# Optimization experiments

Measured on AMD Instinct MI355X. Metric: run time of the kernel, lower is better.

The kernel has to match this reference:

```python
import jax
import jax.numpy as jnp
from jax import lax
import numpy as np

D_MODEL = 1024
BATCH = 32
SEQ = 2048
DEPTH = 1

CTX_LEN = 256
GRID_W = 64
N_SUBLAYERS = 3
D_FF = 2816
FFN_HALF = 0.5
GLA_HEADS = 4
GLA_DK = 64
GLA_DV = 128
GLA_GATE_RANK = 16
GLA_GATE_NORMALIZER = 16.0
HGRN_HEADS = 4
HGRN_DK = 128
HGRN_DV = 128
GLA_QK = GLA_HEADS * GLA_DK
GLA_V = GLA_HEADS * GLA_DV
HGRN_K = HGRN_HEADS * HGRN_DK
HGRN_V = HGRN_HEADS * HGRN_DV
MIX_WIDTH = GLA_V + HGRN_V
IN_SPLITS = (GLA_QK, GLA_QK, GLA_V, GLA_V, GLA_GATE_RANK, GLA_GATE_RANK, HGRN_K, HGRN_K, HGRN_K, HGRN_V, HGRN_V)
IN_WIDTH = sum(IN_SPLITS)
CHUNK = 32
LN_EPS = 1e-5
NORM_EPS = 1e-6
POS_THETA = 10000.0
DN_ALPHA = (2.0 * DEPTH) ** 0.25
DN_BETA = (8.0 * DEPTH) ** -0.25


def layer_norm(x, gain=None, bias=None):
    xf = x.astype(jnp.float32)
    mu = jnp.mean(xf, axis=-1, keepdims=True)
    var = jnp.mean(jnp.square(xf - mu), axis=-1, keepdims=True)
    y = (xf - mu) * lax.rsqrt(var + LN_EPS)
    if gain is not None:
        y = y * gain.astype(jnp.float32) + bias.astype(jnp.float32)
    return y.astype(x.dtype)


def modulate(x, m, i):
    return layer_norm(x) * (1.0 + m[:, 3 * i][:, None, :]) + m[:, 3 * i + 1][:, None, :]


def residual_post_norm(x, y, gate, weight, gain, bias):
    return layer_norm(DN_ALPHA * x + weight * gate[:, None, :] * y, gain, bias)


def swiglu(h, w_in, w_out):
    gate, up = jnp.split(h @ w_in, 2, axis=-1)
    return (jax.nn.silu(gate) * up) @ w_out


def sincos_2d(rows, width, dim):
    r = jnp.repeat(jnp.arange(rows), width)
    col = jnp.tile(jnp.arange(width), rows)
    quarter = dim // 4
    omega = 1.0 / POS_THETA ** (jnp.arange(quarter, dtype=jnp.float32) / quarter)

    def emb(p):
        a = p.astype(jnp.float32)[:, None] * omega[None, :]
        return jnp.concatenate([jnp.sin(a), jnp.cos(a)], axis=-1)

    return jnp.concatenate([emb(r), emb(col)], axis=-1)


def to_heads(a, n_heads):
    b, t, _ = a.shape
    return a.reshape(b, t, n_heads, -1).transpose(0, 2, 1, 3)


def from_heads(a):
    b, h, t, d = a.shape
    return a.transpose(0, 2, 1, 3).reshape(b, t, h * d)


def chunk_gated_linear_attention(q, k, v, log_f, s0):
    bsz, nh, t, _ = q.shape
    dv = v.shape[-1]
    n_chunks = t // CHUNK

    def split(a):
        return a.astype(jnp.float32).reshape(bsz, nh, n_chunks, CHUNK, a.shape[-1]).transpose(2, 0, 1, 3, 4)

    lower_tri = jnp.tril(jnp.ones((CHUNK, CHUNK), dtype=bool))

    def step(s, blk):
        qb, kb, vb, gb = blk
        b = jnp.cumsum(gb, axis=-2)
        b_last = b[..., -1:, :]
        q_dec = qb * jnp.exp(b)
        k_inv = kb * jnp.exp(-b)
        k_tail = kb * jnp.exp(b_last - b)
        att = jnp.where(lower_tri, jnp.einsum("bhik,bhjk->bhij", q_dec, k_inv), 0.0)
        o = jnp.einsum("bhij,bhjv->bhiv", att, vb) + jnp.einsum("bhik,bhkv->bhiv", q_dec, s)
        s_new = jnp.swapaxes(jnp.exp(b_last), -1, -2) * s + jnp.einsum("bhjk,bhjv->bhkv", k_tail, vb)
        return s_new, o

    s_final, o = lax.scan(step, s0.astype(jnp.float32), (split(q), split(k), split(v), split(log_f)))
    return o.transpose(1, 2, 0, 3, 4).reshape(bsz, nh, t, dv), s_final


def bidirectional_scan(lat, ctx):
    q, k_f, k_b, v, g_f, g_b = lat
    qc, kc_f, kc_b, vc, gc_f, gc_b = ctx

    def flip(a):
        return jnp.flip(a, axis=2)

    zero = jnp.zeros(qc.shape[:2] + (qc.shape[-1], vc.shape[-1]), jnp.float32)
    oc_f, sc_f = chunk_gated_linear_attention(qc, kc_f, vc, gc_f, zero)
    oc_b, sc_b = chunk_gated_linear_attention(flip(qc), flip(kc_b), flip(vc), flip(gc_b), zero)
    o_f, _ = chunk_gated_linear_attention(q, k_f, v, g_f, sc_f)
    o_b, _ = chunk_gated_linear_attention(flip(q), flip(k_b), flip(v), flip(g_b), sc_b)
    return o_f + flip(o_b), oc_f + flip(oc_b)


def mixer_features(h, w_in, a2_f, a2_b, a_bias_f, a_bias_b, lb_f, lb_b):
    split_points = np.cumsum(IN_SPLITS)[:-1].tolist()
    (g_q, g_k, g_v, g_gate, g_lr_f, g_lr_b, r_q, r_f_f, r_f_b, r_i, r_gate) = jnp.split(h @ w_in, split_points, axis=-1)

    def gla_log_decay(lr, a2, bias):
        return to_heads(jax.nn.log_sigmoid((lr @ a2 + bias).astype(jnp.float32)) / GLA_GATE_NORMALIZER, GLA_HEADS)

    def hgrn_forget(z, lb):
        f = lb + (1.0 - lb) * jax.nn.sigmoid(z.astype(jnp.float32))
        return to_heads(jnp.log(f), HGRN_HEADS), to_heads(1.0 - f, HGRN_HEADS)

    k_gla = to_heads(g_k, GLA_HEADS)
    gla = (to_heads(g_q * GLA_DK ** -0.5, GLA_HEADS), k_gla, k_gla, to_heads(g_v, GLA_HEADS),
           gla_log_decay(g_lr_f, a2_f, a_bias_f), gla_log_decay(g_lr_b, a2_b, a_bias_b))
    logf_f, k_f = hgrn_forget(r_f_f, lb_f)
    logf_b, k_b = hgrn_forget(r_f_b, lb_b)
    hgrn = (to_heads(jax.nn.silu(r_q) * HGRN_DK ** -0.5, HGRN_HEADS), k_f, k_b, to_heads(r_i, HGRN_HEADS), logf_f, logf_b)
    return gla, hgrn, g_gate, r_gate


def gated_head_norm(o, gain, gate):
    o = o * lax.rsqrt(jnp.mean(jnp.square(o), axis=-1, keepdims=True) + NORM_EPS) * gain.astype(jnp.float32)
    return from_heads(o) * jax.nn.silu(gate.astype(jnp.float32))


def token_mixer(h, hc, with_ctx_output, w_in, a2_f, a2_b, a_bias_f, a_bias_b, lb_f, lb_b, gla_gain, hgrn_gain, w_out):
    gla, hgrn, gla_gate, hgrn_gate = mixer_features(h, w_in, a2_f, a2_b, a_bias_f, a_bias_b, lb_f, lb_b)
    gla_c, hgrn_c, gla_gate_c, hgrn_gate_c = mixer_features(hc, w_in, a2_f, a2_b, a_bias_f, a_bias_b, lb_f, lb_b)
    o_gla, oc_gla = bidirectional_scan(gla, gla_c)
    o_hgrn, oc_hgrn = bidirectional_scan(hgrn, hgrn_c)

    def project(o1, g1, o2, g2):
        merged = jnp.concatenate([gated_head_norm(o1, gla_gain, g1), gated_head_norm(o2, hgrn_gain, g2)], axis=-1)
        return merged.astype(w_out.dtype) @ w_out

    y = project(o_gla, gla_gate, o_hgrn, hgrn_gate)
    yc = project(oc_gla, gla_gate_c, oc_hgrn, hgrn_gate_c) if with_ctx_output else None
    return y, yc


def trunk_layer(x, xc, m, mc, update_ctx, ln_gain, ln_bias, ffn1_w_in, ffn1_w_out, w_mix_in,
                a2_f, a2_b, a_bias_f, a_bias_b, lb_f, lb_b, gla_gain, hgrn_gain, w_mix_out, ffn2_w_in, ffn2_w_out):
    x = residual_post_norm(x, swiglu(modulate(x, m, 0), ffn1_w_in, ffn1_w_out), m[:, 2], FFN_HALF, ln_gain[0], ln_bias[0])
    xc = residual_post_norm(xc, swiglu(modulate(xc, mc, 0), ffn1_w_in, ffn1_w_out), mc[:, 2], FFN_HALF, ln_gain[0], ln_bias[0])
    y, yc = token_mixer(modulate(x, m, 1), modulate(xc, mc, 1), update_ctx, w_mix_in, a2_f, a2_b, a_bias_f, a_bias_b,
                        lb_f, lb_b, gla_gain, hgrn_gain, w_mix_out)
    x = residual_post_norm(x, y, m[:, 5], 1.0, ln_gain[1], ln_bias[1])
    x = residual_post_norm(x, swiglu(modulate(x, m, 2), ffn2_w_in, ffn2_w_out), m[:, 8], FFN_HALF, ln_gain[2], ln_bias[2])
    if update_ctx:
        xc = residual_post_norm(xc, yc, mc[:, 5], 1.0, ln_gain[1], ln_bias[1])
        xc = residual_post_norm(xc, swiglu(modulate(xc, mc, 2), ffn2_w_in, ffn2_w_out), mc[:, 8], FFN_HALF, ln_gain[2], ln_bias[2])
    return x, xc


def setup_inputs(seed: int = 0) -> dict:
    key = jax.random.key(seed)
    ks = jax.random.split(key, 24)
    f32 = jnp.float32

    def w(k, shape, fan_in, scale=1.0):
        return jax.random.normal(k, shape, f32) * (scale * fan_in ** -0.5)

    def noise(k, shape, scale):
        return jax.random.normal(k, shape, f32) * scale

    n_mod = 3 * N_SUBLAYERS
    return {
        "x": jax.random.normal(ks[0], (BATCH, SEQ, D_MODEL), f32),
        "c": jax.random.normal(ks[1], (BATCH, D_MODEL), f32),
        "ctx": jax.random.normal(ks[2], (BATCH, CTX_LEN, D_MODEL), f32),
        "c_ctx": jax.random.normal(ks[3], (D_MODEL,), f32),
        "w_ada": w(ks[4], (DEPTH, D_MODEL, n_mod * D_MODEL), D_MODEL, 0.5),
        "b_ada": noise(ks[5], (DEPTH, n_mod * D_MODEL), 0.02),
        "ln_gain": 1.0 + noise(ks[6], (DEPTH, N_SUBLAYERS, D_MODEL), 0.05),
        "ln_bias": noise(ks[7], (DEPTH, N_SUBLAYERS, D_MODEL), 0.02),
        "ffn1_w_in": w(ks[8], (DEPTH, D_MODEL, 2 * D_FF), D_MODEL),
        "ffn1_w_out": w(ks[9], (DEPTH, D_FF, D_MODEL), D_FF, DN_BETA),
        "w_mix_in": w(ks[10], (DEPTH, D_MODEL, IN_WIDTH), D_MODEL),
        "gla_a2_fwd": w(ks[11], (DEPTH, GLA_GATE_RANK, GLA_QK), GLA_GATE_RANK),
        "gla_a2_bwd": w(ks[12], (DEPTH, GLA_GATE_RANK, GLA_QK), GLA_GATE_RANK),
        "gla_a_bias_fwd": noise(ks[13], (DEPTH, GLA_QK), 0.1),
        "gla_a_bias_bwd": noise(ks[14], (DEPTH, GLA_QK), 0.1),
        "hgrn_lb_logits": noise(ks[15], (2, DEPTH + 1, HGRN_K), 0.1),
        "gla_norm_gain": 1.0 + noise(ks[16], (DEPTH, GLA_DV), 0.05),
        "hgrn_norm_gain": 1.0 + noise(ks[17], (DEPTH, HGRN_DV), 0.05),
        "w_mix_out": w(ks[18], (DEPTH, MIX_WIDTH, D_MODEL), MIX_WIDTH, DN_BETA),
        "ffn2_w_in": w(ks[19], (DEPTH, D_MODEL, 2 * D_FF), D_MODEL),
        "ffn2_w_out": w(ks[20], (DEPTH, D_FF, D_MODEL), D_FF, DN_BETA),
    }


def reference(x, c, ctx, c_ctx, w_ada, b_ada, ln_gain, ln_bias, ffn1_w_in, ffn1_w_out, w_mix_in,
              gla_a2_fwd, gla_a2_bwd, gla_a_bias_fwd, gla_a_bias_bwd, hgrn_lb_logits,
              gla_norm_gain, hgrn_norm_gain, w_mix_out, ffn2_w_in, ffn2_w_out):
    bsz, n_tok, d = x.shape
    rows = n_tok // GRID_W
    x = x + sincos_2d(rows, GRID_W, d).astype(x.dtype)[None]
    xc = ctx
    lb = jnp.cumsum(jax.nn.softmax(hgrn_lb_logits.astype(jnp.float32), axis=1), axis=1)
    n_mod = 3 * N_SUBLAYERS
    for l in range(DEPTH):
        m = (jax.nn.silu(c) @ w_ada[l] + b_ada[l]).reshape(bsz, n_mod, d)
        mc = (jax.nn.silu(c_ctx) @ w_ada[l] + b_ada[l]).reshape(1, n_mod, d)
        x, xc = trunk_layer(x, xc, m, mc, l < DEPTH - 1, ln_gain[l], ln_bias[l], ffn1_w_in[l], ffn1_w_out[l], w_mix_in[l],
                            gla_a2_fwd[l], gla_a2_bwd[l], gla_a_bias_fwd[l], gla_a_bias_bwd[l], lb[0, l], lb[1, l],
                            gla_norm_gain[l], hgrn_norm_gain[l], w_mix_out[l], ffn2_w_in[l], ffn2_w_out[l])
    return x
```

## Files before the change

kernel.hip:

```cpp
#include <hip/hip_runtime.h>
#include <hip/hip_cooperative_groups.h>
#include <cstdio>
#include <cstdint>
namespace cg = cooperative_groups;
namespace pg8 {
#define PG8_LAS __attribute__((address_space(3)))
typedef unsigned short bf16_t;
typedef short bf16x8 __attribute__((ext_vector_type(8)));
typedef float f32x4 __attribute__((ext_vector_type(4)));
typedef unsigned u32x4 __attribute__((ext_vector_type(4)));
constexpr int BM = 256, BK = 64, HALF = 128, HTB = HALF * BK * 2  , STAGE_BYTES = 8 * HTB, NXCD = 8, WGM = 8;

__host__ __device__ __forceinline__ int lds_byte(int r, int c) { const int st = (r >> 4) * 2 + (c >> 5), rr = r & 15, cc = c & 31, ob = rr * 64 + cc * 2; return st * 1024 + (ob ^ (((ob >> 9) & 1) << 5)); }
__host__ __device__ __forceinline__ void stage_rc(int b, int& R, int& C) { const int st = b / 1024, sb = b % 1024, swz = sb ^ (((sb >> 9) & 1) << 5); R = (st >> 1) * 16 + swz / 64; C = (st & 1) * 32 + (swz % 64) / 2; }
__host__ __device__ __forceinline__ int perm32(int rho) { const int n = rho >> 4, i = rho & 15; return 8 * (i >> 2) + 4 * n + (i & 3); }

struct Unit { int pm, pn; };
struct Gemm { const bf16_t* A; const bf16_t* Bt; int M, N, K; };

struct StaticOrder {
    int nM, nN, nwg, G, c;
    __host__ __device__ void init(int M, int N, int G_, int c_) { nM = M / BM; nN = N / BM; nwg = nM * nN; G = G_; c = c_; }
    __host__ __device__ bool next(int i, Unit& u) const {
        const long L = (long)i * G + c; if (L >= nwg) return false;
// ... 186 lines not shown
            const char* a1 = cA + (size_t)(t + 1) * kstep;
            const char* a2 = last ? nA : cA + (size_t)(t + 2) * kstep; const char* b2 = last ? nB : cB + (size_t)(t + 2) * kstep;
            const char* a3 = a2 + kstep; const char* b3 = b2 + kstep;
            if (last && has_next) S.a_ready(nxt);
            if constexpr (SP2) {
            PG8_LDB(B0, 0, 0); PG8_LDB(B1, 0, 1); PG8_SCHED; PG8_LDA(At, 0, 0); PG8_STAGE(PG8_SA(1, 1), a1 + hstep, voffA);
            PG8_WAIT_V(8); PG8_WAIT_L(0); PG8_BAR; PG8_MMA(0, 0, At, B0); PG8_MMA(0, 1, At, B1); PG8_BAR; PG8_SCHED;
            PG8_LDA(At, 0, 1); PG8_STAGE(PG8_SB(0, 0), b2, voffB); PG8_STAGE(PG8_SB(0, 1), b2 + hstep, voffB); PG8_STAGE(PG8_SA(0, 0), a2, voffA);
            PG8_WAIT_V(8); PG8_WAIT_L(0); PG8_BAR; PG8_MMA(1, 0, At, B0); PG8_MMA(1, 1, At, B1); PG8_BAR; PG8_SCHED;
            PG8_LDB(B0, 1, 0); PG8_LDB(B1, 1, 1); PG8_SCHED; PG8_LDA(At, 1, 0); PG8_STAGE(PG8_SA(0, 1), a2 + hstep, voffA);
            PG8_WAIT_V(8); PG8_WAIT_L(0); PG8_BAR; PG8_MMA(0, 0, At, B0); PG8_MMA(0, 1, At, B1); PG8_BAR; PG8_SCHED;
            PG8_LDA(At, 1, 1); PG8_STAGE(PG8_SB(1, 0), b3, voffB); PG8_STAGE(PG8_SB(1, 1), b3 + hstep, voffB); PG8_STAGE(PG8_SA(1, 0), a3, voffA);
            PG8_WAIT_V(8); PG8_WAIT_L(0); PG8_BAR; PG8_MMA(1, 0, At, B0); PG8_MMA(1, 1, At, B1); PG8_BAR; PG8_SCHED;
            } else {
            PG8_LDB(B0, 0, 0); PG8_SCHED; PG8_LDA(At, 0, 0); PG8_STAGE(PG8_SA(1, 1), a1 + hstep, voffA);
            PG8_WAIT_L(8); PG8_BAR; PG8_WAIT_L(0); PG8_MMA(0, 0, At, B0); PG8_BAR; PG8_SCHED;
            PG8_LDB(B1, 0, 1); PG8_STAGE(PG8_SB(0, 0), b2, voffB);
            PG8_BAR; PG8_WAIT_L(0); PG8_MMA(0, 1, At, B1); PG8_BAR;
            PG8_LDA(At, 0, 1); PG8_STAGE(PG8_SA(0, 0), a2, voffA);
            PG8_BAR; PG8_WAIT_L(0); PG8_MMA(1, 0, At, B0); PG8_BAR; PG8_SCHED;
            PG8_STAGE(PG8_SB(0, 1), b2 + hstep, voffB);
            PG8_WAIT_V(6); PG8_BAR; PG8_MMA(1, 1, At, B1); PG8_BAR;
            PG8_LDB(B0, 1, 0); PG8_SCHED; PG8_LDA(At, 1, 0); PG8_STAGE(PG8_SA(0, 1), a2 + hstep, voffA);
            PG8_WAIT_L(8); PG8_BAR; PG8_WAIT_L(0); PG8_MMA(0, 0, At, B0); PG8_BAR; PG8_SCHED;
            PG8_LDB(B1, 1, 1); PG8_STAGE(PG8_SB(1, 0), b3, voffB);
            PG8_BAR; PG8_WAIT_L(0); PG8_MMA(0, 1, At, B1); PG8_BAR;
            PG8_LDA(At, 1, 1); PG8_STAGE(PG8_SA(1, 0), a3, voffA);
            PG8_BAR; PG8_WAIT_L(0); PG8_MMA(1, 0, At, B0); PG8_BAR; PG8_SCHED;
            PG8_STAGE(PG8_SB(1, 1), b3 + hstep, voffB);
            PG8_WAIT_V(6); PG8_BAR; PG8_MMA(1, 1, At, B1); PG8_BAR;
            }
        }
        if constexpr (ALIGN_EPI) { if (wr == 0) PG8_BAR; }
        if constexpr (!Epi::AFTER_DRAIN) { E(acc, cur, wr, wc, fr, fq); S.done(cur); }
        if (!has_next) break;
#pragma unroll
        for (int a = 0; a < 2; ++a)
#pragma unroll
            for (int b = 0; b < 2; ++b)
#pragma unroll
                for (int m = 0; m < 4; ++m)
#pragma unroll
                    for (int n = 0; n < 2; ++n) acc[a][b][m][n] = (f32x4){0.f, 0.f, 0.f, 0.f};
        cur = nxt; cA = nA; cB = nB; ++ui;
        if constexpr (ALIGN_EPI) { if (wr == 1) PG8_BAR; }
    }
    PG8_WAIT_V(0);
    if constexpr (!ALIGN_EPI) { if (wr == 0) PG8_BAR; }
    PG8_BAR;
    if constexpr (Epi::AFTER_DRAIN) { E.fused(acc, cur, wr, wc, fr, fq, lds, wid, lane); S.done(cur); }
#undef PG8_SA
#undef PG8_SB
#undef PG8_STAGE
#undef PG8_LDA
#undef PG8_LDB
#undef PG8_MMA
#undef PG8_WAIT_V
#undef PG8_WAIT_L
#undef PG8_BAR
#undef PG8_SCHED
}
}

#define LAS __attribute__((address_space(3)))
typedef unsigned short bf16;
typedef float f32x4 __attribute__((ext_vector_type(4)));
typedef float f32x16 __attribute__((ext_vector_type(16)));
typedef short bf16x8 __attribute__((ext_vector_type(8)));
typedef short s16x4 __attribute__((ext_vector_type(4)));
typedef unsigned u32x4 __attribute__((ext_vector_type(4)));
typedef unsigned u32x2 __attribute__((ext_vector_type(2)));

constexpr int D = 1024, NB = 32, T = 2048, TC = 256, DFF = 2816;
constexpr int MLAT = NB * T, MCTX = NB * TC, MALL = MLAT + MCTX;
constexpr int FMROWS = 75008;
constexpr int FW = 4352;
constexpr int GQ = 0, GK = 256, GV = 512, GG = 1024, HQ = 1536, HFF = 2048, HFB = 2560, HI = 3072, HG = 3584, LRF = 4096, LRB = 4112;
constexpr float LN_EPS = 1e-5f, NORM_EPS = 1e-6f;
constexpr float DN_ALPHA = 1.189207115002721f;
constexpr size_t MiB = 1u << 20;
constexpr size_t WS_M = 0, WS_TAB = 2 * MiB, WS_W1IN = 3 * MiB, WS_W1OUT = 14 * MiB, WS_WMIX = 20 * MiB, WS_WMO = 29 * MiB, WS_W2IN = 31 * MiB, WS_W2OUT = 42 * MiB,
                 WS_XC = 48 * MiB, WS_H = 80 * MiB, WS_OB = 224 * MiB, WS_FEAT = 352 * MiB, WS_END = 976 * MiB;
constexpr size_t WS_STATS = WS_TAB + 384 * 1024;
constexpr int LDS_BYTES = 147456;

struct Args {
    const float *x, *c, *ctx, *c_ctx, *w_ada, *b_ada, *ln_gain, *ln_bias, *ffn1_w_in, *ffn1_w_out, *w_mix_in, *a2_f, *a2_b, *abias_f, *abias_b, *lb_logits,
                *gla_gain, *hgrn_gain, *w_mix_out, *ffn2_w_in, *ffn2_w_out;
    float* out; unsigned char* ws; int ph_lo, ph_hi;
};

__device__ __forceinline__ unsigned f2bf(float f) { unsigned u = __builtin_bit_cast(unsigned, f); return (u + 0x7fffu + ((u >> 16) & 1u)) >> 16; }
__device__ __forceinline__ unsigned pk2(float lo, float hi) { return f2bf(lo) | (f2bf(hi) << 16); }
__device__ __forceinline__ float bf2f(unsigned short v) { return __builtin_bit_cast(float, (unsigned)v << 16); }
__device__ __forceinline__ float wave_sum(float v) {
#pragma unroll
    for (int o = 1; o < 64; o <<= 1) v += __shfl_xor(v, o);
    return v;
}
#define LDS_WAIT() asm volatile("s_waitcnt lgkmcnt(0)" ::: "memory")

__device__ __forceinline__ int remap_row(int kind, int n) {
    if (kind == 1) { const int half = n >= DFF ? 1 : 0, j = n - half * DFF; return 256 * (j >> 7) + 128 * half + (j & 127); }
    if (kind == 2) { return n < 1536 ? n : (n < 1568 ? 4096 + (n - 1536) : n - 32); }
    return n;
}
__device__ __forceinline__ void p0_transpose_item(const float* W, int K, int N, bf16* WT, int kind, LAS float* scr, int item, int lane) {
    const int nblk = N / 32, kb = item / nblk, nb = item % nblk, k0 = 64 * kb, n0 = 32 * nb;
    const int r0 = remap_row(kind, n0);
#pragma unroll 8
    for (int i = 0; i < 32; ++i) { const int kk = 2 * i + (lane >> 5); scr[kk * 33 + (lane & 31)] = W[(size_t)(k0 + kk) * N + n0 + (lane & 31)]; }
    LDS_WAIT(); asm volatile("" ::: "memory");
    const int c = lane & 7;
#pragma unroll
    for (int j = 0; j < 4; ++j) { const int n = (lane >> 3) + 8 * j; const LAS float* s = scr + (8 * c) * 33 + n;
        u32x4 o; o.x = pk2(s[0 * 33], s[1 * 33]); o.y = pk2(s[2 * 33], s[3 * 33]); o.z = pk2(s[4 * 33], s[5 * 33]); o.w = pk2(s[6 * 33], s[7 * 33]);
        *(u32x4*)(WT + (size_t)(r0 + n) * K + k0 + 8 * c) = o; }
    LDS_WAIT(); asm volatile("" ::: "memory");
}
__device__ __forceinline__ void p0_prologue(const Args& a, LAS unsigned char* lds) {
    const int tid = threadIdx.x, lane = tid & 63, wave = tid >> 6;
    const int G = gridDim.x, gw = blockIdx.x * 8 + wave, NGW = G * 8;
    unsigned char* ws = a.ws;
    {
        LAS float* scr = (LAS float*)(lds + wave * 16384);
        constexpr int I_IN = (D / 64) * (2 * DFF / 32), I_OUT = (DFF / 64) * (D / 32), I_MIX = (D / 64) * (4128 / 32), I_MO = (D / 64) * (D / 32);
        constexpr int NITEMS = 2 * I_IN + 2 * I_OUT + I_MIX + I_MO;
        for (int it = gw; it < NITEMS; it += NGW) {
            int r = it;
            if (r < I_IN) { p0_transpose_item(a.ffn1_w_in, D, 2 * DFF, (bf16*)(ws + WS_W1IN), 1, scr, r, lane); continue; } r -= I_IN;
            if (r < I_IN) { p0_transpose_item(a.ffn2_w_in, D, 2 * DFF, (bf16*)(ws + WS_W2IN), 1, scr, r, lane); continue; } r -= I_IN;
            if (r < I_OUT) { p0_transpose_item(a.ffn1_w_out, DFF, D, (bf16*)(ws + WS_W1OUT), 0, scr, r, lane); continue; } r -= I_OUT;
            if (r < I_OUT) { p0_transpose_item(a.ffn2_w_out, DFF, D, (bf16*)(ws + WS_W2OUT), 0, scr, r, lane); continue; } r -= I_OUT;
            if (r < I_MIX) { p0_transpose_item(a.w_mix_in, D, 4128, (bf16*)(ws + WS_WMIX), 2, scr, r, lane); continue; } r -= I_MIX;
            p0_transpose_item(a.w_mix_out, D, D, (bf16*)(ws + WS_WMO), 0, scr, r, lane);
        }
        u32x4* z = (u32x4*)((bf16*)(ws + WS_WMIX) + (size_t)4128 * D);
        for (int i = blockIdx.x * 512 + tid; i < 224 * D / 8; i += G * 512) z[i] = (u32x4){0u, 0u, 0u, 0u};
        float* tab = (float*)(ws + WS_TAB);
        for (int i = blockIdx.x * 512 + tid; i < 64 * 256; i += G * 512) { const int p = i >> 8, q = i & 255;
            const float omega = 1.0f / powf(10000.0f, (float)q * (1.0f / 256.0f)); const float ang = (float)p * omega;
            tab[p * 512 + q] = sinf(ang); tab[p * 512 + 256 + q] = cosf(ang); }
    }
    {
        float* oml = (float*)(ws + WS_TAB + 256 * 1024);
        for (int i = blockIdx.x * 512 + tid; i < 1024; i += G * 512) { const int dr = i >> 9, k = i & 511; const float l0 = a.lb_logits[dr * 1024 + k], l1 = a.lb_logits[dr * 1024 + 512 + k];
            oml[i] = 1.0f - 1.0f / (1.0f + expf(l1 - l0)); }
    }
    __syncthreads();
    for (int item = blockIdx.x; item < 9216 / 64; item += G) {
        LAS float* sc = (LAS float*)lds;
        for (int i = tid; i < 33 * 1024; i += 512) { const float v = i < 32 * 1024 ? a.c[i] : a.c_ctx[i - 32 * 1024]; sc[i] = v / (1.0f + __expf(-v)); }
        __syncthreads();
        float acc[33];
#pragma unroll
        for (int b = 0; b < 33; ++b) acc[b] = 0.f;
        const int n = item * 64 + lane;
        for (int k = wave * 128; k < wave * 128 + 128; ++k) { const float wv = a.w_ada[(size_t)k * 9216 + n];
#pragma unroll
            for (int b = 0; b < 33; ++b) acc[b] += sc[b * 1024 + k] * wv; }
        __syncthreads();
        LAS float* red = (LAS float*)lds;
#pragma unroll
        for (int b = 0; b < 33; ++b) red[(wave * 33 + b) * 64 + lane] = acc[b];
        __syncthreads();
        float* mt = (float*)(ws + WS_M);
        for (int i = tid; i < 33 * 64; i += 512) { const int b = i >> 6, l = i & 63; float s = 0.f;
#pragma unroll
            for (int w = 0; w < 8; ++w) s += red[(w * 33 + b) * 64 + l];
            mt[(size_t)b * 9216 + item * 64 + l] = s + a.b_ada[item * 64 + l]; }
        __syncthreads();
    }
}

template <int MODE>
__device__ __forceinline__ void ln_load(const Args& a, int r, int lane, f32x4 (&v)[4]) {
    const bool lat = r < MLAT;
    if (MODE == 0) {
        const float* src = lat ? a.x + (size_t)r * D : a.ctx + (size_t)(r - MLAT) * D;
#pragma unroll
        for (int j = 0; j < 4; ++j) v[j] = *((const f32x4*)src + lane + 64 * j);
    } else {
        const float* Xrow = lat ? a.out + (size_t)r * D : (const float*)(a.ws + WS_XC) + (size_t)(r - MLAT) * D;
#pragma unroll
        for (int j = 0; j < 4; ++j) v[j] = *((const f32x4*)Xrow + lane + 64 * j);
    }
}
template <int MODE>
__device__ __forceinline__ void ln_finish(const Args& a, int sub, int li, int r, int lane, f32x4 (&v)[4]) {
    const float* mt = (const float*)(a.ws + WS_M);
    const float* tab = (const float*)(a.ws + WS_TAB);
    bf16* H = (bf16*)(a.ws + WS_H);
    const bool lat = r < MLAT; const int b = lat ? (r >> 11) : 32;
    float* Xrow = lat ? a.out + (size_t)r * D : (float*)(a.ws + WS_XC) + (size_t)(r - MLAT) * D;
    if (MODE == 0) {
        if (lat) { const int t = r & 2047; const float* tr = tab + (t >> 6) * 512; const float* tcl = tab + (t & 63) * 512;
            v[0] += *((const f32x4*)tr + lane); v[1] += *((const f32x4*)tr + lane + 64); v[2] += *((const f32x4*)tcl + lane); v[3] += *((const f32x4*)tcl + lane + 64); }
    } else {
        float s = 0.f;
#pragma unroll
        for (int j = 0; j < 4; ++j) s += (v[j].x + v[j].y) + (v[j].z + v[j].w);
        const float mean = wave_sum(s) * (1.f / D); float s2 = 0.f;
#pragma unroll
        for (int j = 0; j < 4; ++j) { v[j] = v[j] - mean; s2 += (v[j].x * v[j].x + v[j].y * v[j].y) + (v[j].z * v[j].z + v[j].w * v[j].w); }
        const float rstd = 1.f / sqrtf(wave_sum(s2) * (1.f / D) + LN_EPS);
        const float* gn = a.ln_gain + li * D; const float* bs = a.ln_bias + li * D;
#pragma unroll
        for (int j = 0; j < 4; ++j) { const f32x4 g4 = *((const f32x4*)gn + lane + 64 * j), b4 = *((const f32x4*)bs + lane + 64 * j); v[j] = v[j] * rstd * g4 + b4; if (MODE == 2) *((f32x4*)Xrow + lane + 64 * j) = v[j]; }
        if (MODE == 1 && lane == 0) { float* st = (float*)(a.ws + WS_STATS) + 2 * (size_t)r; st[0] = mean; st[1] = rstd; }
    }
    if (MODE != 2) {
        float s = 0.f;
#pragma unroll
        for (int j = 0; j < 4; ++j) s += (v[j].x + v[j].y) + (v[j].z + v[j].w);
        const float mean = wave_sum(s) * (1.f / D); float s2 = 0.f;
#pragma unroll
        for (int j = 0; j < 4; ++j) { v[j] = v[j] - mean; s2 += (v[j].x * v[j].x + v[j].y * v[j].y) + (v[j].z * v[j].z + v[j].w * v[j].w); }
        const float rstd = 1.f / sqrtf(wave_sum(s2) * (1.f / D) + LN_EPS);
        const float* m0 = mt + ((size_t)b * 9 + 3 * sub) * D; const float* m1 = m0 + D;
        u32x2* o8 = (u32x2*)(H + (size_t)r * D) + lane;
#pragma unroll
        for (int j = 0; j < 4; ++j) { const f32x4 s4 = *((const f32x4*)m0 + lane + 64 * j), t4 = *((const f32x4*)m1 + lane + 64 * j);
            const f32x4 h = v[j] * rstd * (s4 + 1.0f) + t4; u32x2 w; w.x = pk2(h.x, h.y); w.y = pk2(h.z, h.w); o8[64 * j] = w; }
    }
}
template <int MODE>
__device__ __forceinline__ void ln_pass(const Args& a, int sub, int li, int nrows) {
    const int tid = threadIdx.x, lane = tid & 63, wave = tid >> 6;
    const int gw = blockIdx.x * 8 + wave, NGW = gridDim.x * 8;
    for (int r = gw; r < nrows; r += 2 * NGW) {
        const int r2 = r + NGW; const bool two = r2 < nrows;
        f32x4 va[4], vb[4];
        ln_load<MODE>(a, r, lane, va);
        if (two) ln_load<MODE>(a, r2, lane, vb);
        ln_finish<MODE>(a, sub, li, r, lane, va);
        if (two) ln_finish<MODE>(a, sub, li, r2, lane, vb);
    }
}
__device__ __forceinline__ float silu_q(float g) { return g * __builtin_amdgcn_rcpf(1.0f + __expf(-g)); }

#define BAR_LDS() do { asm volatile("s_waitcnt lgkmcnt(0)" ::: "memory"); __builtin_amdgcn_s_barrier(); asm volatile("" ::: "memory"); } while (0)
#define MFMA32(a_, b_, c_) __builtin_amdgcn_mfma_f32_32x32x16_bf16((a_), (b_), (c_), 0, 0, 0)
typedef float f32x2_t __attribute__((ext_vector_type(2)));
typedef __bf16 bf16x2_t __attribute__((ext_vector_type(2)));
__device__ __forceinline__ unsigned cvtpk(float lo, float hi) { f32x2_t v = {lo, hi}; bf16x2_t b = __builtin_convertvector(v, bf16x2_t); return __builtin_bit_cast(unsigned, b); }
__device__ __forceinline__ bf16x8 pack8(const f32x16& x, int s) {
    u32x4 p; p.x = cvtpk(x[8 * s], x[8 * s + 1]); p.y = cvtpk(x[8 * s + 2], x[8 * s + 3]); p.z = cvtpk(x[8 * s + 4], x[8 * s + 5]); p.w = cvtpk(x[8 * s + 6], x[8 * s + 7]);
    return __builtin_bit_cast(bf16x8, p);
}
__device__ __forceinline__ int scan_base(int s, int dir, int b) {
    if (s < 8) return MLAT + b * TC + 32 * (dir ? 7 - s : s);
    return b * T + 32 * (dir ? 63 - (s - 8) : s - 8);
}
__device__ __forceinline__ const bf16* fptr(const bf16* F, int col, size_t row) { return F + ((size_t)(col >> 7) * FMROWS + row) * 128 + (col & 127); }
template <int DK>
__device__ __forceinline__ void scan_item(const Args& a, LAS unsigned char* lds, const int b, const int head) {
    constexpr bool HGR = (DK == 128);
    constexpr int TPT = DK / 8, NG = 32 / TPT, QS = DK + 8, TS = 40;
    constexpr int VS = 136;
    constexpr int OFF_QD = 0, OFF_KI = OFF_QD + 32 * QS * 2, OFF_KT = OFF_KI + 32 * QS * 2, OFF_VT = OFF_KT + DK * TS * 2, OFF_DEC = OFF_VT + 128 * TS * 2,
                  OFF_CS = OFF_DEC + DK * 4, OFF_SSQ = OFF_CS + NG * DK * 4, OFF_RQ = OFF_SSQ + 512, OFF_RK = OFF_RQ + 32 * QS * 2, OFF_RV = OFF_RK + 32 * QS * 2,
                  OFF_RL = OFF_RV + 32 * VS * 2, OFF_ZL = OFF_RL + 32 * 16 * 2, DIRB = 68608;
    static_assert((HGR ? OFF_ZL : OFF_ZL + 32 * 64 * 4) <= DIRB - 512 && 2 * DIRB <= LDS_BYTES, "scan LDS map");
    const int tid = threadIdx.x, lane = tid & 63, wave = tid >> 6, dir = wave >> 2, dvq = wave & 3, gt = tid & 255;
    const int l31 = lane & 31, h = lane >> 5;
    LAS unsigned char* L = lds + dir * DIRB;
    LAS bf16* QD = (LAS bf16*)(L + OFF_QD); LAS bf16* KI = (LAS bf16*)(L + OFF_KI); LAS bf16* KT = (LAS bf16*)(L + OFF_KT); LAS bf16* VT = (LAS bf16*)(L + OFF_VT);
    LAS float* DEC = (LAS float*)(L + OFF_DEC); LAS float* CS = (LAS float*)(L + OFF_CS); LAS float* SSQ = (LAS float*)(L + OFF_SSQ);
    LAS bf16* RQ = (LAS bf16*)(L + OFF_RQ); LAS bf16* RK = (LAS bf16*)(L + OFF_RK); LAS bf16* RV = (LAS bf16*)(L + OFF_RV); LAS bf16* RL = (LAS bf16*)(L + OFF_RL); LAS float* ZL = (LAS float*)(L + OFF_ZL);
    const bf16* F = (const bf16*)(a.ws + WS_FEAT);
    bf16* OB = (bf16*)(a.ws + WS_OB); bf16* MG = (bf16*)(a.ws + WS_H);
    const int c = gt % DK, tg = gt / DK;
    const int vn = gt & 127, vth = gt >> 7;
    float abias = 0.f;
    const int lrw = dir ? 2 : 0;
    bf16x8 a2b[2];
#pragma unroll
    for (int j = 0; j < 2; ++j) a2b[j] = (bf16x8){0, 0, 0, 0, 0, 0, 0, 0};
    if (!HGR) { const float* a2 = dir ? a.a2_b : a.a2_f;
        if (dvq == lrw) {
#pragma unroll
            for (int j = 0; j < 2; ++j) { const float* ap = a2 + (8 * h) * 256 + head * 64 + 32 * j + l31; u32x4 w;
                w.x = cvtpk(ap[0], ap[256]); w.y = cvtpk(ap[512], ap[768]); w.z = cvtpk(ap[1024], ap[1280]); w.w = cvtpk(ap[1536], ap[1792]); a2b[j] = __builtin_bit_cast(bf16x8, w); } }
        abias = (dir ? a.abias_b : a.abias_f)[head * 64 + c]; }
    const int qcol0 = HGR ? HQ + head * 128 : GQ + head * 64;
    const int kcol0 = HGR ? (dir ? HFB : HFF) + head * 128 : GK + head * 64;
    const int vcol0 = (HGR ? HI : GV) + head * 128;
    const int lrcol = dir ? LRB : LRF;
    const int gcol = (HGR ? HG : GG) + head * 128;
    const int mcol = (HGR ? 512 : 0) + head * 128;
    const float* gain = HGR ? a.hgrn_gain : a.gla_gain;
    const float qscale = HGR ? 0.08838834764831845f : 0.125f;

    LAS float* GN = (LAS float*)(L + DIRB - 512);
    if (gt < 128) GN[gt] = gain[gt];
    f32x16 S[DK / 32];
#pragma unroll
    for (int t = 0; t < DK / 32; ++t)
#pragma unroll
        for (int r = 0; r < 16; ++r) S[t][r] = 0.f;

    constexpr int NVQ = DK / 64, VPR = DK / 8;
    u32x4 Rq[NVQ], Rk[NVQ], Rv[2], Rl = (u32x4){0u, 0u, 0u, 0u};
#define SCAN_LOAD(s_) do { const int base_ = scan_base((s_), dir, b) + ((s_) < 8 ? 1152 : b * 36); \
        _Pragma("unroll") for (int i = 0; i < NVQ; ++i) { const int vid = gt + 256 * i, ti = vid / VPR, cv = vid % VPR; const size_t row = (size_t)(base_ + (dir ? 31 - ti : ti)); \
            Rq[i] = *(const u32x4*)fptr(F, qcol0 + 8 * cv, row); Rk[i] = *(const u32x4*)fptr(F, kcol0 + 8 * cv, row); } \
        _Pragma("unroll") for (int i = 0; i < 2; ++i) { const int vid = gt + 256 * i, ti = vid >> 4, cv = vid & 15; const size_t row = (size_t)(base_ + (dir ? 31 - ti : ti)); \
            Rv[i] = *(const u32x4*)fptr(F, vcol0 + 8 * cv, row); } \
        if (!HGR && dvq == lrw) { const int ti = lane >> 1; const size_t row = (size_t)(base_ + (dir ? 31 - ti : ti)); Rl = *(const u32x4*)fptr(F, lrcol + 8 * (lane & 1), row); } } while (0)
#define SCAN_STORE_RAW() do { \
        _Pragma("unroll") for (int i = 0; i < NVQ; ++i) { const int vid = gt + 256 * i, ti = vid / VPR, cv = vid % VPR; *(LAS u32x4*)(RQ + ti * QS + 8 * cv) = Rq[i]; *(LAS u32x4*)(RK + ti * QS + 8 * cv) = Rk[i]; } \
        _Pragma("unroll") for (int i = 0; i < 2; ++i) { const int vid = gt + 256 * i, ti = vid >> 4, cv = vid & 15; *(LAS u32x4*)(RV + ti * VS + 8 * cv) = Rv[i]; } \
        if (!HGR && dvq == lrw) { *(LAS u32x4*)(RL + (lane >> 1) * 16 + 8 * (lane & 1)) = Rl; \
            asm volatile("s_waitcnt lgkmcnt(0)" ::: "memory"); \
            const bf16x8 la_ = *(const LAS bf16x8*)(RL + l31 * 16 + 8 * h); \
            _Pragma("unroll") for (int j = 0; j < 2; ++j) { f32x16 z_; _Pragma("unroll") for (int r = 0; r < 16; ++r) z_[r] = 0.f; \
                z_ = MFMA32(la_, a2b[j], z_); \
                _Pragma("unroll") for (int r = 0; r < 16; ++r) ZL[((r & 3) + 8 * (r >> 2) + 4 * h) * 64 + 32 * j + l31] = z_[r]; } } } while (0)
    SCAN_LOAD(0);
    SCAN_STORE_RAW();
    __syncthreads();
    for (int s = 0; s < 72; ++s) {
// ... 75 lines not shown
#pragma unroll
                for (int t = 0; t < 2; ++t)
#pragma unroll
                    for (int u = 0; u < 2; ++u) { qlo[t][u] = *(const LAS s16x4*)(QD + l31 * QS + 64 * tb + 32 * t + 16 * u + 4 * h); qhi[t][u] = *(const LAS s16x4*)(QD + l31 * QS + 64 * tb + 32 * t + 16 * u + 8 + 4 * h); }
                SB();
#pragma unroll
                for (int t = 0; t < 2; ++t) {
                    const bf16x8 sa0 = pack8(S[2 * tb + t], 0), sa1 = pack8(S[2 * tb + t], 1);
                    OT = MFMA32(sa0, __builtin_shufflevector(qlo[t][0], qhi[t][0], 0, 1, 2, 3, 4, 5, 6, 7), OT);
                    OT = MFMA32(sa1, __builtin_shufflevector(qlo[t][1], qhi[t][1], 0, 1, 2, 3, 4, 5, 6, 7), OT);
                }
            }
#pragma unroll
            for (int r = 0; r < 16; ++r) { const int j = (r & 3) + 8 * (r >> 2) + 4 * h; if (j > l31) accT0[r] = 0.f; }
            OT = MFMA32(__builtin_shufflevector(vlo[0], vhi[0], 0, 1, 2, 3, 4, 5, 6, 7), pack8(accT0, 0), OT);
            OT = MFMA32(__builtin_shufflevector(vlo[1], vhi[1], 0, 1, 2, 3, 4, 5, 6, 7), pack8(accT0, 1), OT);
        }
        {
            bf16x8 vtb[2];
#pragma unroll
            for (int u = 0; u < 2; ++u) vtb[u] = *(const LAS bf16x8*)(VT + (32 * dvq + l31) * TS + 16 * u + 8 * h);
#pragma unroll
            for (int tb = 0; tb < DK / 64; ++tb) {
                bf16x8 kta[2][2];
#pragma unroll
                for (int t = 0; t < 2; ++t)
#pragma unroll
                    for (int u = 0; u < 2; ++u) kta[t][u] = *(const LAS bf16x8*)(KT + (64 * tb + 32 * t + l31) * TS + 16 * u + 8 * h);
#pragma unroll
                for (int t = 0; t < 2; ++t)
#pragma unroll
                    for (int g4 = 0; g4 < 4; ++g4) { const f32x4 d4 = *(const LAS f32x4*)(DEC + 64 * tb + 32 * t + 8 * g4 + 4 * h); const int tt = 2 * tb + t;
                        S[tt][4 * g4] *= d4.x; S[tt][4 * g4 + 1] *= d4.y; S[tt][4 * g4 + 2] *= d4.z; S[tt][4 * g4 + 3] *= d4.w; }
                SB();
#pragma unroll
                for (int u = 0; u < 2; ++u)
#pragma unroll
                    for (int t = 0; t < 2; ++t) S[2 * tb + t] = MFMA32(kta[t][u], vtb[u], S[2 * tb + t]);
            }
        }
#undef SB
        if (is_out) {
            const size_t row = orow;
            if (!second) {
#pragma unroll
                for (int g4 = 0; g4 < 4; ++g4) { u32x2 w; w.x = cvtpk(OT[4 * g4], OT[4 * g4 + 1]); w.y = cvtpk(OT[4 * g4 + 2], OT[4 * g4 + 3]);
                    *(u32x2*)(OB + ((size_t)(mcol >> 7) * MLAT + row) * 128 + 32 * dvq + 8 * g4 + 4 * h) = w; }
            } else {
                float ss = 0.f;
#pragma unroll
                for (int g4 = 0; g4 < 4; ++g4) { const u32x2 w = pob[g4];
                    OT[4 * g4] += __builtin_bit_cast(float, w.x << 16); OT[4 * g4 + 1] += __builtin_bit_cast(float, w.x & 0xffff0000u);
                    OT[4 * g4 + 2] += __builtin_bit_cast(float, w.y << 16); OT[4 * g4 + 3] += __builtin_bit_cast(float, w.y & 0xffff0000u); }
#pragma unroll
                for (int r = 0; r < 16; ++r) ss += OT[r] * OT[r];
                ss += __shfl_xor(ss, 32);
                if (h == 0) SSQ[dvq * 32 + l31] = ss;
                BAR_LDS();
                const float tot = (SSQ[l31] + SSQ[32 + l31]) + (SSQ[64 + l31] + SSQ[96 + l31]);
                const float rs = 1.0f / sqrtf(tot * (1.0f / 128.0f) + NORM_EPS);
#pragma unroll
                for (int g4 = 0; g4 < 4; ++g4) { const int vc = 32 * dvq + 8 * g4 + 4 * h;
                    const u32x2 gw = pgt[g4]; const f32x4 gn = *(const LAS f32x4*)(GN + vc);
                    const float y0 = OT[4 * g4] * rs * gn.x * __builtin_bit_cast(float, gw.x << 16), y1 = OT[4 * g4 + 1] * rs * gn.y * __builtin_bit_cast(float, gw.x & 0xffff0000u);
                    const float y2 = OT[4 * g4 + 2] * rs * gn.z * __builtin_bit_cast(float, gw.y << 16), y3 = OT[4 * g4 + 3] * rs * gn.w * __builtin_bit_cast(float, gw.y & 0xffff0000u);
                    u32x2 w; w.x = cvtpk(y0, y1); w.y = cvtpk(y2, y3);
                    *(u32x2*)(MG + row * D + mcol + vc) = w; }
            }
        }
        if (s + 1 < 72) SCAN_STORE_RAW();
        if (s == 39) __syncthreads(); else BAR_LDS();
    }
#undef SCAN_LOAD
#undef SCAN_STORE_RAW
}

__global__ void __launch_bounds__(512, 2) mega(Args a) {
    extern __shared__ __attribute__((aligned(16))) unsigned char lds_raw[];
    LAS unsigned char* lds = (LAS unsigned char*)lds_raw;
    cg::grid_group grid = cg::this_grid();
    unsigned char* ws = a.ws;
    const int lo = a.ph_lo, hi = a.ph_hi;
#define IN(k) (lo <= (k) && (k) < hi)
#define SEAM(k) do { if (IN(k) && IN((k) + 1)) grid.sync(); } while (0)
    float* xc = (float*)(ws + WS_XC); const float* mt = (const float*)(ws + WS_M);
    pg8::bf16_t* H = (pg8::bf16_t*)(ws + WS_H); pg8::bf16_t* HID = (pg8::bf16_t*)(ws + WS_FEAT); pg8::bf16_t* FEAT = (pg8::bf16_t*)(ws + WS_FEAT);
    const int G = gridDim.x, cu = blockIdx.x;

    if (IN(0)) p0_prologue(a, lds);
    SEAM(0);
    if (IN(1)) ln_pass<0>(a, 0, 0, MALL);
    SEAM(1);
    if (IN(2)) { pg8::Gemm g{H, (const pg8::bf16_t*)(ws + WS_W1IN), MALL, 2 * DFF, D}; pg8::StaticOrder S; S.init(MALL, 2 * DFF, G, cu);
        pg8::EpiSwiGLU E{HID, DFF}; pg8::gemm_phase<pg8::EpiSwiGLU, pg8::StaticOrder, true, true>(lds, g, S, E); }
    SEAM(2);
    if (IN(3)) { pg8::Gemm g{HID, (const pg8::bf16_t*)(ws + WS_W1OUT), MALL, D, DFF}; pg8::StaticOrder S; S.init(MALL, D, G, cu);
        pg8::EpiResid E{a.out, xc, mt, 2, 0.5f, DN_ALPHA, a.x, a.ctx, (const float*)(ws + WS_TAB), nullptr, nullptr, nullptr}; pg8::gemm_phase<pg8::EpiResid, pg8::StaticOrder, true, true>(lds, g, S, E); }
    SEAM(3);
    if (IN(4)) ln_pass<1>(a, 1, 0, MALL);
    SEAM(4);
    if (IN(5)) { pg8::Gemm g{H, (const pg8::bf16_t*)(ws + WS_WMIX), MALL, FW, D}; pg8::MixOrder S; S.init(G, cu);
        pg8::EpiFeat E{FEAT, FMROWS, (const float*)(ws + WS_TAB + 256 * 1024)}; pg8::gemm_phase<pg8::EpiFeat, pg8::MixOrder, true, true>(lds, g, S, E); }
    SEAM(5);
    if (IN(6)) {
        if (cu < 256) { const int item = cu; const int b = item >> 3, grp = (item >> 2) & 1, head = item & 3;
            if (grp) scan_item<128>(a, lds, b, head); else scan_item<64>(a, lds, b, head); }
    }
    SEAM(6);
    if (IN(7)) { pg8::Gemm g{H, (const pg8::bf16_t*)(ws + WS_WMO), MLAT, D, D}; pg8::StaticOrder S; S.init(MLAT, D, G, cu);
        pg8::EpiResid E{a.out, xc, mt, 5, 1.0f, DN_ALPHA, nullptr, nullptr, nullptr, (const float*)(ws + WS_STATS), a.ln_gain, a.ln_bias}; pg8::gemm_phase<pg8::EpiResid, pg8::StaticOrder, true, true>(lds, g, S, E); }
    SEAM(7);
    if (IN(8)) ln_pass<1>(a, 2, 1, MLAT);
    SEAM(8);
    if (IN(9)) { pg8::Gemm g{H, (const pg8::bf16_t*)(ws + WS_W2IN), MLAT, 2 * DFF, D}; pg8::StaticOrder S; S.init(MLAT, 2 * DFF, G, cu);
        pg8::EpiSwiGLU E{HID, DFF}; pg8::gemm_phase<pg8::EpiSwiGLU, pg8::StaticOrder, true, true>(lds, g, S, E); }
    SEAM(9);
    if (IN(10)) { pg8::Gemm g{HID, (const pg8::bf16_t*)(ws + WS_W2OUT), MLAT, D, DFF}; pg8::StaticOrder S; S.init(MLAT, D, G, cu);
        pg8::EpiResid E{a.out, xc, mt, 8, 0.5f, DN_ALPHA, nullptr, nullptr, nullptr, (const float*)(ws + WS_STATS), a.ln_gain + D, a.ln_bias + D}; pg8::gemm_phase<pg8::EpiResid, pg8::StaticOrder, true, true>(lds, g, S, E); }
    SEAM(10);
    if (IN(11)) ln_pass<2>(a, 0, 2, MLAT);
#undef IN
#undef SEAM
}

extern "C" void kernel_launch(void* const* d_in, const int* in_sizes, int n_in, void* d_out, int out_size, void* d_ws, size_t ws_size, hipStream_t stream) {
    static int grid = 0;
    if (grid == 0) {
        if (n_in != 21 || out_size != MLAT * D || ws_size < WS_END) { fprintf(stderr, "kernel_launch: unexpected shapes: n_in %d out %d ws %zu (need %zu)\n", n_in, out_size, ws_size, (size_t)WS_END); grid = -1; return; }
        int dev = 0, cus = 0, per_cu = 0;
        (void)hipGetDevice(&dev); (void)hipDeviceGetAttribute(&cus, hipDeviceAttributeMultiprocessorCount, dev);
        (void)hipFuncSetAttribute((const void*)mega, hipFuncAttributeMaxDynamicSharedMemorySize, LDS_BYTES);
        (void)hipOccupancyMaxActiveBlocksPerMultiprocessor(&per_cu, (const void*)mega, 512, LDS_BYTES);
        (void)hipGetLastError();
        grid = cus > 0 ? cus : 256; if (grid < 256) fprintf(stderr, "kernel_launch: this kernel needs >= 256 CUs (scan phase: one item per workgroup)\n");
        if (per_cu < 1) fprintf(stderr, "kernel_launch: occupancy query reports %d blocks per CU\n", per_cu);
    }
    if (grid < 0) return;
    Args a{};
    const float** p = (const float**)&a;
    for (int i = 0; i < 21; ++i) p[i] = (const float*)d_in[i];
    a.out = (float*)d_out; a.ws = (unsigned char*)d_ws; a.ph_lo = 0; a.ph_hi = 12;
    void* args[] = {&a};
    hipError_t e = hipLaunchCooperativeKernel((void*)mega, dim3(grid), dim3(512), args, LDS_BYTES, stream);
    if (e != hipSuccess) fprintf(stderr, "cooperative launch failed: %s (grid %d)\n", hipGetErrorString(e), grid);
}
```

Measured before the change: 4.265 ms.

## Replace cooperative grid.sync with hierarchical per-XCD atomic barrier

Swaps the cooperative-groups grid barrier at every phase seam after the first for a custom two-level barrier. Workgroups first arrive on a per-XCD counter, and only the last arriver of each XCD touches a global top-level counter before releasing its XCD through a generation word. This is meant to reduce cross-die atomic contention and barrier latency between the many phases. It adds a workspace memset per launch, relies on spin loops with timeout escapes, and uses explicit fences whose correctness is delicate.

New measurement: 4.107 ms. -3.7%, faster.

```diff
diff --git a/kernel.hip b/kernel.hip
--- a/kernel.hip
+++ b/kernel.hip
@@ -292,6 +292,7 @@
 constexpr size_t WS_M = 0, WS_TAB = 2 * MiB, WS_W1IN = 3 * MiB, WS_W1OUT = 14 * MiB, WS_WMIX = 20 * MiB, WS_WMO = 29 * MiB, WS_W2IN = 31 * MiB, WS_W2OUT = 42 * MiB,
                  WS_XC = 48 * MiB, WS_H = 80 * MiB, WS_OB = 224 * MiB, WS_FEAT = 352 * MiB, WS_END = 976 * MiB;
 constexpr size_t WS_STATS = WS_TAB + 384 * 1024;
+constexpr size_t WS_BAR = WS_M + 1536 * 1024;
 constexpr int LDS_BYTES = 147456;
 
 struct Args {
@@ -448,6 +449,75 @@
     }
 }
 __device__ __forceinline__ float silu_q(float g) { return g * __builtin_amdgcn_rcpf(1.0f + __expf(-g)); }
+
+#define XB_TMO      128
+#define XB_XCNT(j)  (256  + 64 * (j))
+#define XB_XSUB(j)  (1280 + 64 * (j))
+#define XB_XGEN(j)  (2304 + 64 * (j))
+#define XB_TOP      3328
+#define XB_TOPGEN   3392
+#define XCD_BAR_WORDS 3456
+#define XB_SPIN_CAP (1u << 18)
+
+__device__ __forceinline__ unsigned xb_ld(unsigned* p)              { return __hip_atomic_load(p, __ATOMIC_RELAXED, __HIP_MEMORY_SCOPE_AGENT); }
+__device__ __forceinline__ unsigned xb_add(unsigned* p, unsigned v) { return __hip_atomic_fetch_add(p, v, __ATOMIC_RELAXED, __HIP_MEMORY_SCOPE_AGENT); }
+__device__ __forceinline__ unsigned xb_xcc_id() { return (unsigned)__builtin_amdgcn_s_getreg((3 << 11) | 20) & 0xFu; }
+#define XB_SPIN(cond, bar) do { unsigned _sp = 0; while (cond) { __builtin_amdgcn_s_sleep(1); \
+    if ((++_sp & 255u) == 0u) { if (xb_ld(&(bar)[XB_TMO])) break; if (_sp > XB_SPIN_CAP) { atomicAdd(&(bar)[XB_TMO], 1u); break; } } } } while (0)
+
+struct XcdBarrier {
+    unsigned* bar; unsigned x;
+    volatile LAS unsigned* st;
+};
+
+__device__ __forceinline__ XcdBarrier xcd_barrier_post(unsigned* bar, volatile LAS unsigned* st) {
+    XcdBarrier b; b.bar = bar; b.x = xb_xcc_id(); b.st = st;
+    if (threadIdx.x == 0) (void)xb_add(&bar[XB_XCNT(b.x)], 1u);
+    return b;
+}
+__device__ __forceinline__ void xcd_barrier_complete(unsigned* bar, unsigned x, unsigned& nloc, unsigned& nx) {
+    const unsigned G = gridDim.x * gridDim.y * gridDim.z;
+    unsigned sum, cnt, mine, sp = 0u;
+    for (;;) {
+        sum = 0u; cnt = 0u; mine = 0u;
+#pragma unroll
+        for (unsigned j = 0; j < 16; ++j) { const unsigned c = xb_ld(&bar[XB_XCNT(j)]); sum += c; cnt += (c > 0u) ? 1u : 0u; mine = (j == x) ? c : mine; }
+        if (sum == G) break;
+        __builtin_amdgcn_s_sleep(1);
+        if ((++sp & 255u) == 0u) { if (xb_ld(&bar[XB_TMO])) break; if (sp > XB_SPIN_CAP) { atomicAdd(&bar[XB_TMO], 1u); break; } }
+    }
+    nloc = mine > 0u ? mine : 1u; nx = cnt > 0u ? cnt : 1u;
+}
+
+__device__ __forceinline__ void xcd_barrier(const XcdBarrier& b) {
+    asm volatile("s_waitcnt vmcnt(0)" ::: "memory");
+    __syncthreads();
+    if (threadIdx.x == 0) {
+        unsigned* bar = b.bar;
+        __builtin_amdgcn_s_waitcnt(0);
+        unsigned nloc = b.st[0], nx = b.st[1];
+        if (nloc == 0u) { xcd_barrier_complete(bar, b.x, nloc, nx); b.st[0] = nloc; b.st[1] = nx; }
+        const unsigned old = xb_add(&bar[XB_XSUB(b.x)], 1u);
+        const unsigned gen = old / nloc;
+        if (old + 1u == (gen + 1u) * nloc) {
+            __builtin_amdgcn_fence(__ATOMIC_RELEASE, "agent");
+            asm volatile("s_waitcnt vmcnt(0)" ::: "memory");
+            const unsigned og = xb_add(&bar[XB_TOP], 1u);
+            const unsigned tg = og / nx;
+            if (og + 1u == (tg + 1u) * nx) xb_add(&bar[XB_TOPGEN], 1u);
+            else XB_SPIN(xb_ld(&bar[XB_TOPGEN]) == tg, bar);
+            __builtin_amdgcn_fence(__ATOMIC_ACQUIRE, "agent");
+            xb_add(&bar[XB_XGEN(b.x)], 1u);
+            asm volatile("s_waitcnt vmcnt(0)" ::: "memory");
+        } else {
+            XB_SPIN(xb_ld(&bar[XB_XGEN(b.x)]) == gen, bar);
+            __builtin_amdgcn_fence(__ATOMIC_ACQUIRE, "agent");
+            asm volatile("s_waitcnt vmcnt(0)" ::: "memory");
+        }
+    }
+    __syncthreads();
+}
+
 
 #define BAR_LDS() do { asm volatile("s_waitcnt lgkmcnt(0)" ::: "memory"); __builtin_amdgcn_s_barrier(); asm volatile("" ::: "memory"); } while (0)
 #define MFMA32(a_, b_, c_) __builtin_amdgcn_mfma_f32_32x32x16_bf16((a_), (b_), (c_), 0, 0, 0)
@@ -689,7 +759,11 @@
     unsigned char* ws = a.ws;
     const int lo = a.ph_lo, hi = a.ph_hi;
 #define IN(k) (lo <= (k) && (k) < hi)
-#define SEAM(k) do { if (IN(k) && IN((k) + 1)) grid.sync(); } while (0)
+#define SEAM(k) do { if (IN(k) && IN((k) + 1)) { if ((k) == 0) grid.sync(); else xcd_barrier(bar); } } while (0)
+    volatile LAS unsigned* MISC = (volatile LAS unsigned*)(lds + LDS_BYTES - 64);
+    if (threadIdx.x < 16) MISC[threadIdx.x] = 0u;
+    __syncthreads();
+    XcdBarrier bar = xcd_barrier_post((unsigned*)(a.ws + WS_BAR), MISC);
     float* xc = (float*)(ws + WS_XC); const float* mt = (const float*)(ws + WS_M);
     pg8::bf16_t* H = (pg8::bf16_t*)(ws + WS_H); pg8::bf16_t* HID = (pg8::bf16_t*)(ws + WS_FEAT); pg8::bf16_t* FEAT = (pg8::bf16_t*)(ws + WS_FEAT);
     const int G = gridDim.x, cu = blockIdx.x;
@@ -743,6 +817,7 @@
         if (per_cu < 1) fprintf(stderr, "kernel_launch: occupancy query reports %d blocks per CU\n", per_cu);
     }
     if (grid < 0) return;
+    if (hipMemsetAsync((char*)d_ws + WS_BAR, 0, 16384, stream) != hipSuccess) { fprintf(stderr, "kernel_launch: hipMemsetAsync of the barrier words failed\n"); return; }
     Args a{};
     const float** p = (const float**)&a;
     for (int i = 0; i < 21; ++i) p[i] = (const float*)d_in[i];
```
